# Kernel tuning notes

Measured on AMD Instinct MI355X. Metric: run time of the kernel, lower is better.

Reference implementation:

```python
import math
import jax
import jax.numpy as jnp
from jax import lax

D_MODEL = 1024
BATCH = 4
SEQ = 4096
DEPTH = 2

GRID_W = 64
CTX_LEN = 256
EPS = 1e-6
N_MOD = 6

MLA_HEADS = 4
Q_LORA = 256
KV_LORA = 128
QK_NOPE = 64
QK_ROPE = 32
V_HEAD = 64
MLA_WIDTH = MLA_HEADS * V_HEAD
MLA_SCALE = (QK_NOPE + QK_ROPE) ** -0.5
ROPE_THETA = 10000.0
Q_BLOCK = 128

SC_WIDTH = 256
SC_KERNEL = 3

SSD_HEADS = 8
SSD_HEAD_DIM = 64
SSD_WIDTH = SSD_HEADS * SSD_HEAD_DIM
SSD_GROUPS = 2
SSD_STATE = 64
SSD_CONV = 3
SSD_CHUNK = 128
SSD_GN = SSD_GROUPS * SSD_STATE
SSD_XBC = SSD_WIDTH + 2 * SSD_GN

D_MIX = MLA_WIDTH + SC_WIDTH + SSD_WIDTH
IN_MLA = Q_LORA + KV_LORA + QK_ROPE
IN_SC = 3 * SC_WIDTH
IN_SSD = SSD_WIDTH + SSD_XBC + 2 * SSD_HEADS
D_IN = IN_MLA + IN_SC + IN_SSD
D_FF = 4 * D_MODEL


def _rms_norm(x, g):
    xf = x.astype(jnp.float32)
    y = xf * lax.rsqrt(jnp.mean(xf * xf, axis=-1, keepdims=True) + EPS)
    return (y * g.astype(jnp.float32)).astype(x.dtype)


def _modulate(h, shift, scale):
    return h * (1 + scale) + shift


def _dwconv(x, w):
    k = w.shape[0]
    return lax.conv_general_dilated(
        x, w[:, None, :].astype(x.dtype), window_strides=(1,),
        padding=[(k // 2, k // 2)], dimension_numbers=('NWC', 'WIO', 'NWC'),
        feature_group_count=x.shape[-1])


def _axial_rope_tables(rows):
    half = QK_ROPE // 2
    inv_freq = ROPE_THETA ** (-jnp.arange(0, half, 2, dtype=jnp.float32) / half)
    row = jnp.repeat(jnp.arange(rows, dtype=jnp.float32), GRID_W)
    col = jnp.tile(jnp.arange(GRID_W, dtype=jnp.float32), rows)
    ang_r = row[:, None] * inv_freq
    ang_c = col[:, None] * inv_freq
    ang = jnp.concatenate([ang_r, ang_r, ang_c, ang_c], axis=-1)
    return jnp.cos(ang), jnp.sin(ang)


def _apply_rope(x, cos, sin):
    xf = x.astype(jnp.float32)
    a, b, c, d = jnp.split(xf, 4, axis=-1)
    rot = jnp.concatenate([-b, a, -d, c], axis=-1)
    return (xf * cos + rot * sin).astype(x.dtype)


def _split_in(u):
    return u[..., :IN_MLA], u[..., IN_MLA:IN_MLA + IN_SC], u[..., IN_MLA + IN_SC:]


def _mla_kv(u, kv_g, w_ukv, rope):
    b, l, _ = u.shape
    ckv = _rms_norm(u[..., Q_LORA:Q_LORA + KV_LORA], kv_g)
    kv = (ckv @ w_ukv).reshape(b, l, MLA_HEADS, QK_NOPE + V_HEAD)
    k_nope, v = kv[..., :QK_NOPE], kv[..., QK_NOPE:]
    k_rope = u[..., Q_LORA + KV_LORA:]
    if rope is not None:
        k_rope = _apply_rope(k_rope, rope[0], rope[1])
    k_rope = jnp.broadcast_to(k_rope[:, :, None, :], (b, l, MLA_HEADS, QK_ROPE))
    return jnp.concatenate([k_nope, k_rope], axis=-1), v


def _mla_q(u, q_g, w_uq, rope):
    b, l, _ = u.shape
    cq = _rms_norm(u[..., :Q_LORA], q_g)
    q = (cq @ w_uq).reshape(b, l, MLA_HEADS, QK_NOPE + QK_ROPE)
    if rope is not None:
        q_rope = _apply_rope(q[..., QK_NOPE:], rope[0][:, None, :], rope[1][:, None, :])
        q = jnp.concatenate([q[..., :QK_NOPE], q_rope], axis=-1)
    return q


def _softmax_attend(q, k, v):
    s = jnp.einsum('bqhd,bkhd->bhqk', q, k).astype(jnp.float32) * MLA_SCALE
    p = jax.nn.softmax(s, axis=-1).astype(v.dtype)
    return jnp.einsum('bhqk,bkhd->bqhd', p, v)


def _blocked_attention(q, k, v):
    b, l, h, d = q.shape
    nb = l // Q_BLOCK
    qb = q.reshape(b, nb, Q_BLOCK, h, d).transpose(1, 0, 2, 3, 4)
    o = lax.map(lambda qi: _softmax_attend(qi, k, v), qb)
    return o.transpose(1, 0, 2, 3, 4).reshape(b, l, h * V_HEAD)


def _short_conv(u, w):
    gate_b, gate_c, val = jnp.split(u, 3, axis=-1)
    return gate_b * _dwconv(gate_c * val, w)


def _segsum_exp(cs):
    t = cs.shape[-1]
    diff = cs[..., :, None] - cs[..., None, :]
    mask = jnp.tril(jnp.ones((t, t), dtype=bool))
    return jnp.exp(jnp.where(mask, diff, -jnp.inf))


def _ssd_chunked(xs, dt, a, bm, cm, h0):
    b, l, h, p = xs.shape
    nc = l // SSD_CHUNK
    rep = h // SSD_GROUPS
    f32 = jnp.float32
    xdt = (xs.astype(f32) * dt[..., None]).reshape(b, nc, SSD_CHUNK, h, p)
    bc = jnp.repeat(bm.astype(f32), rep, axis=2).reshape(b, nc, SSD_CHUNK, h, SSD_STATE)
    cc = jnp.repeat(cm.astype(f32), rep, axis=2).reshape(b, nc, SSD_CHUNK, h, SSD_STATE)
    la = (dt * a).reshape(b, nc, SSD_CHUNK, h).transpose(0, 3, 1, 2)
    cs = jnp.cumsum(la, axis=-1)
    scores = jnp.einsum('bclhn,bcshn->bhcls', cc, bc) * _segsum_exp(cs)
    y_diag = jnp.einsum('bhcls,bcshp->bclhp', scores, xdt)
    decay_states = jnp.exp(cs[..., -1:] - cs).transpose(0, 2, 3, 1)
    states = jnp.einsum('bclhn,bclhp->bchpn', bc, xdt * decay_states[..., None])
    states = jnp.concatenate([h0[:, None], states], axis=1)
    chunk_tot = jnp.pad(cs[..., -1], ((0, 0), (0, 0), (1, 0)))
    decay_chunk = _segsum_exp(jnp.cumsum(chunk_tot, axis=-1))
    new_states = jnp.einsum('bhzc,bchpn->bzhpn', decay_chunk, states)
    state_decay = jnp.exp(cs).transpose(0, 2, 3, 1)[..., None]
    y_off = jnp.einsum('bclhn,bchpn->bclhp', cc, new_states[:, :-1]) * state_decay
    y = (y_diag + y_off).reshape(b, l, h, p)
    return y, new_states[:, -1]


def _ssd_prepare(u, conv_w, conv_b, dt_bias):
    b, l, _ = u.shape
    z = u[..., :SSD_WIDTH]
    xbc = jax.nn.silu(_dwconv(u[..., SSD_WIDTH:SSD_WIDTH + SSD_XBC], conv_w) + conv_b)
    xs = xbc[..., :SSD_WIDTH].reshape(b, l, SSD_HEADS, SSD_HEAD_DIM)
    bm = xbc[..., SSD_WIDTH:SSD_WIDTH + SSD_GN].reshape(b, l, SSD_GROUPS, SSD_STATE)
    cm = xbc[..., SSD_WIDTH + SSD_GN:].reshape(b, l, SSD_GROUPS, SSD_STATE)
    dt_raw = u[..., SSD_WIDTH + SSD_XBC:].reshape(b, l, 2, SSD_HEADS).astype(jnp.float32)
    dt = jax.nn.softplus(dt_raw + dt_bias.astype(jnp.float32))
    return z, xs, bm, cm, dt


def _bidir_ssd(xs, bm, cm, dt, a, h0):
    flip = lambda t: jnp.flip(t, axis=1)
    xs2 = jnp.stack([xs, flip(xs)])
    bm2 = jnp.stack([bm, flip(bm)])
    cm2 = jnp.stack([cm, flip(cm)])
    dt2 = jnp.stack([dt[:, :, 0], flip(dt[:, :, 1])])
    y2, h_final = jax.vmap(_ssd_chunked)(xs2, dt2, a, bm2, cm2, h0)
    return y2[0] + flip(y2[1]), h_final


def _ssd_output(y, xs, z, d_skip, norm_g):
    b, l = z.shape[0], z.shape[1]
    y = (y + d_skip.astype(jnp.float32)[:, None] * xs.astype(jnp.float32)).reshape(b, l, SSD_WIDTH)
    g = (y * jax.nn.silu(z.astype(jnp.float32))).reshape(b, l, SSD_GROUPS, SSD_WIDTH // SSD_GROUPS)
    g = g * lax.rsqrt(jnp.mean(g * g, axis=-1, keepdims=True) + EPS)
    return (g.reshape(b, l, SSD_WIDTH) * norm_g.astype(jnp.float32)).astype(z.dtype)


def _ffn_sublayer(x, shift, scale, gate, p):
    h = _modulate(_rms_norm(x, p['g_pre_ffn']), shift, scale)
    f = jnp.square(jax.nn.relu(h @ p['w_ff1'])) @ p['w_ff2']
    return x + gate * _rms_norm(f, p['g_post_ffn'])


def _layer(x, xc, mod, mod_c, rope, need_ctx, p):
    sh1, sc1, g1, sh2, sc2, g2 = jnp.split(mod[:, None, :], N_MOD, axis=-1)
    csh1, csc1, cg1, csh2, csc2, cg2 = jnp.split(mod_c, N_MOD, axis=-1)
    bsz, lc = xc.shape[0], xc.shape[1]

    h = _modulate(_rms_norm(x, p['g_pre_mix']), sh1, sc1)
    hc = _modulate(_rms_norm(xc, p['g_pre_mix']), csh1, csc1)
    ua, us, um = _split_in(h @ p['w_in'])
    uca, ucs, ucm = _split_in(hc @ p['w_in'])

    k, v = _mla_kv(ua, p['mla_kv_norm'], p['w_ukv'], rope)
    kc, vc = _mla_kv(uca, p['mla_kv_norm'], p['w_ukv'], None)
    q = _mla_q(ua, p['mla_q_norm'], p['w_uq'], rope)
    y_att = _blocked_attention(q, jnp.concatenate([kc, k], axis=1), jnp.concatenate([vc, v], axis=1))

    y_sc = _short_conv(us, p['sc_conv_w'])

    a = -jnp.exp(p['ssd_a_log'].astype(jnp.float32))
    zc, xsc, bmc, cmc, dtc = _ssd_prepare(ucm, p['ssd_conv_w'], p['ssd_conv_b'], p['ssd_dt_bias'])
    z, xs, bm, cm, dt = _ssd_prepare(um, p['ssd_conv_w'], p['ssd_conv_b'], p['ssd_dt_bias'])
    h0 = jnp.zeros((2, bsz, SSD_HEADS, SSD_HEAD_DIM, SSD_STATE), jnp.float32)
    yc_scan, h_ctx = _bidir_ssd(xsc, bmc, cmc, dtc, a, h0)
    y_scan, _ = _bidir_ssd(xs, bm, cm, dt, a, h_ctx)
    y_ssd = _ssd_output(y_scan, xs, z, p['ssd_d'], p['ssd_norm'])

    y = jnp.concatenate([y_att, y_sc, y_ssd], axis=-1) @ p['w_out']
    x = x + g1 * _rms_norm(y, p['g_post_mix'])
    x = _ffn_sublayer(x, sh2, sc2, g2, p)

    if need_ctx:
        qc = _mla_q(uca, p['mla_q_norm'], p['w_uq'], None)
        yc_att = _softmax_attend(qc, kc, vc).reshape(bsz, lc, MLA_WIDTH)
        yc_sc = _short_conv(ucs, p['sc_conv_w'])
        yc_ssd = _ssd_output(yc_scan, xsc, zc, p['ssd_d'], p['ssd_norm'])
        yc = jnp.concatenate([yc_att, yc_sc, yc_ssd], axis=-1) @ p['w_out']
        xc = xc + cg1 * _rms_norm(yc, p['g_post_mix'])
        xc = _ffn_sublayer(xc, csh2, csc2, cg2, p)
    return x, xc


def setup_inputs(seed: int = 0) -> dict:
    key = jax.random.key(seed)
    k = jax.random.split(key, 25)
    f32 = jnp.float32
    L = DEPTH

    def nrm(i, shape, scale):
        return jax.random.normal(k[i], shape, f32) * scale

    def gain(i, shape):
        return 1.0 + 0.1 * jax.random.normal(k[i], shape, f32)

    dt0 = jnp.exp(jax.random.uniform(k[16], (L, 2, SSD_HEADS), f32, math.log(1e-3), math.log(1e-1)))
    return {
        'x': nrm(0, (BATCH, SEQ, D_MODEL), 1.0),
        'c': nrm(1, (BATCH, D_MODEL), 1.0),
        'ctx': nrm(2, (BATCH, CTX_LEN, D_MODEL), 1.0),
        'c_ctx': nrm(3, (D_MODEL,), 1.0),
        'w_mod': nrm(4, (L, D_MODEL, N_MOD * D_MODEL), 0.5 * D_MODEL ** -0.5),
        'b_mod': nrm(5, (L, N_MOD * D_MODEL), 0.02),
        'g_pre_mix': gain(6, (L, D_MODEL)),
        'w_in': nrm(7, (L, D_MODEL, D_IN), D_MODEL ** -0.5),
        'mla_q_norm': gain(8, (L, Q_LORA)),
        'w_uq': nrm(9, (L, Q_LORA, MLA_HEADS * (QK_NOPE + QK_ROPE)), Q_LORA ** -0.5),
        'mla_kv_norm': gain(10, (L, KV_LORA)),
        'w_ukv': nrm(11, (L, KV_LORA, MLA_HEADS * (QK_NOPE + V_HEAD)), KV_LORA ** -0.5),
        'sc_conv_w': nrm(12, (L, SC_KERNEL, SC_WIDTH), SC_KERNEL ** -0.5),
        'ssd_conv_w': nrm(13, (L, SSD_CONV, SSD_XBC), SSD_CONV ** -0.5),
        'ssd_conv_b': nrm(14, (L, SSD_XBC), 0.02),
        'ssd_a_log': jnp.log(jax.random.uniform(k[15], (L, 2, SSD_HEADS), f32, 1.0, 16.0)),
        'ssd_dt_bias': dt0 + jnp.log(-jnp.expm1(-dt0)),
        'ssd_d': gain(17, (L, SSD_HEADS)),
# ... rest of the reference not shown
```

## Files before the change

### kernel.hip

```cpp
#include <hip/hip_runtime.h>
#include <hip/hip_cooperative_groups.h>
#include <stdint.h>
#include <stdio.h>
namespace cg = cooperative_groups;

#ifndef MEGA
#define MEGA 1
#endif
#ifndef REP_GEMM
#define REP_GEMM 1
#endif
#ifndef REP_ATT
#define REP_ATT 1
#endif
#ifndef REP_SSD
#define REP_SSD 1
#endif

typedef unsigned short bf16_t;
using bf16x8 = __attribute__((ext_vector_type(8))) short;
using s16x4  = __attribute__((ext_vector_type(4))) short;
using f32x4  = __attribute__((ext_vector_type(4))) float;
using f32x16 = __attribute__((ext_vector_type(16))) float;
using u32x4  = __attribute__((ext_vector_type(4))) unsigned;
// ... 426 lines not shown
    float4 g0 = *(const float4*)(ng + lane * 8), g1 = *(const float4*)(ng + lane * 8 + 4);
    u32x4 o;
    o[0] = pack2(lo2f(v[0]) * rstd * g0.x, hi2f(v[0]) * rstd * g0.y);
    o[1] = pack2(lo2f(v[1]) * rstd * g0.z, hi2f(v[1]) * rstd * g0.w);
    o[2] = pack2(lo2f(v[2]) * rstd * g1.x, hi2f(v[2]) * rstd * g1.y);
    o[3] = pack2(lo2f(v[3]) * rstd * g1.z, hi2f(v[3]) * rstd * g1.w);
    *(u32x4*)ptr = o;
  }
}

constexpr int GST = 80;
constexpr int GBUF = 2 * 128 * GST;
template <bool GN, class Epi>
DI void gemm_tile(const bf16_t* __restrict__ A, int lda, const bf16_t* __restrict__ Bt, int K, int row0, int col0, char* smem, Epi epi, const float* __restrict__ ssq = nullptr) {
  bf16_t* S0 = (bf16_t*)smem;
  const int tid = ltid(), wid = tid >> 6, lane = tid & 63, wr = wid >> 1, wc = wid & 1, fr = lane & 15, fq = lane >> 4;
  f32x4 acc[4][4];
#pragma unroll
  for (int m = 0; m < 4; ++m)
#pragma unroll
    for (int n = 0; n < 4; ++n) acc[m][n] = f32x4{0.f, 0.f, 0.f, 0.f};
  u32x4 ra[4], rb[4];
  const int sr = tid >> 3, sp = tid & 7;
  const bf16_t* ga = A + (size_t)(row0 + sr) * lda + sp * 8;
  const bf16_t* gb = Bt + (size_t)(col0 + sr) * K + sp * 8;
  auto gload = [&](int k0) {
#pragma unroll
    for (int i = 0; i < 4; ++i) {
      ra[i] = *(const u32x4*)(ga + (size_t)(32 * i) * lda + k0);
      rb[i] = *(const u32x4*)(gb + (size_t)(32 * i) * K + k0);
    }
  };
  gload(0);
  float gs[4][2];
  if (GN) {
#pragma unroll
    for (int i = 0; i < 4; ++i) {
      const float4 s0 = *(const float4*)(ssq + (size_t)(row0 + sr + 32 * i) * 8), s1 = *(const float4*)(ssq + (size_t)(row0 + sr + 32 * i) * 8 + 4);
      gs[i][0] = rsqrtf((s0.x + s0.y + s0.z + s0.w) * (1.f / 256) + EPS);
      gs[i][1] = rsqrtf((s1.x + s1.y + s1.z + s1.w) * (1.f / 256) + EPS);
    }
  }
  auto swrite = [&](int kt) {
    if (GN && kt >= 8) {
      const int g = (kt - 8) >> 2;
#pragma unroll
      for (int i = 0; i < 4; ++i) {
        const float sc = g ? gs[i][1] : gs[i][0];
#pragma unroll
        for (int jj = 0; jj < 4; ++jj) ra[i][jj] = pack2(lo2f(ra[i][jj]) * sc, hi2f(ra[i][jj]) * sc);
      }
    }
    bf16_t* As = S0 + (kt & 1) * GBUF;
    bf16_t* Bs = As + 128 * GST;
#pragma unroll
    for (int i = 0; i < 4; ++i) {
      *(u32x4*)(As + (sr + 32 * i) * GST + sp * 8) = ra[i];
      *(u32x4*)(Bs + (sr + 32 * i) * GST + sp * 8) = rb[i];
    }
  };
  const int KT = K / 64;
  swrite(0);
  if (KT > 1) gload(64);
  __syncthreads();
  for (int kt = 0; kt < KT; ++kt) {
    const bf16_t* As = S0 + (kt & 1) * GBUF;
    const bf16_t* Bs = As + 128 * GST;
#pragma unroll
    for (int ks = 0; ks < 2; ++ks) {
      bf16x8 af[4], bfr[4];
#pragma unroll
      for (int m = 0; m < 4; ++m) af[m] = *(const bf16x8*)(As + (wr * 64 + m * 16 + fr) * GST + ks * 32 + fq * 8);
#pragma unroll
      for (int n = 0; n < 4; ++n) bfr[n] = *(const bf16x8*)(Bs + (wc * 64 + n * 16 + fr) * GST + ks * 32 + fq * 8);
#pragma unroll
      for (int m = 0; m < 4; ++m)
#pragma unroll
        for (int n = 0; n < 4; ++n) acc[m][n] = MFMA16(bfr[n], af[m], acc[m][n]);
      if (ks == 0 && kt + 1 < KT) {
        swrite(kt + 1);
        if (kt + 2 < KT) gload((kt + 2) * 64);
      }
    }
    __syncthreads();
  }
  float rsc[4];
#pragma unroll
  for (int m = 0; m < 4; ++m) rsc[m] = epi.scale(row0 + wr * 64 + m * 16 + fr);
#pragma unroll
  for (int m = 0; m < 4; ++m)
#pragma unroll
    for (int n = 0; n < 4; ++n) epi(row0 + wr * 64 + m * 16 + fr, col0 + wc * 64 + n * 16 + fq * 4, acc[m][n], rsc[m]);
}

template <class Epi>
DI void gemm_tile_glds(const bf16_t* __restrict__ A, int lda, const bf16_t* __restrict__ Bt, int ldb, int K, int row0, int col0, char* smem, Epi epi) {
  const int tid = ltid(), wid = tid >> 6, lane = tid & 63, wr = wid >> 1, wc = wid & 1, fr = lane & 15, fq = lane >> 4;
  f32x4 acc[4][4];
#pragma unroll
  for (int m = 0; m < 4; ++m)
#pragma unroll
    for (int n = 0; n < 4; ++n) acc[m][n] = f32x4{0.f, 0.f, 0.f, 0.f};
  const int crow = tid >> 3, cslot = tid & 7, cpart = cslot ^ (crow & 7);
  const bf16_t* ga = A + (size_t)(row0 + crow) * lda + cpart * 8;
  const bf16_t* gb = Bt + (size_t)(col0 + crow) * ldb + cpart * 8;
  auto issue = [&](int kt, int stage) {
    char* sa = smem + stage * 32768 + tid * 16;
#pragma unroll
    for (int i = 0; i < 4; ++i) {
      __builtin_amdgcn_global_load_lds((const unsigned*)(ga + (size_t)(32 * i) * lda + kt * 64), (__attribute__((address_space(3))) unsigned*)(sa + i * 4096), 16, 0, 0);
      __builtin_amdgcn_global_load_lds((const unsigned*)(gb + (size_t)(32 * i) * ldb + kt * 64), (__attribute__((address_space(3))) unsigned*)(sa + 16384 + i * 4096), 16, 0, 0);
    }
  };
  const int KT = K / 64;
  issue(0, 0);
  asm volatile("s_waitcnt vmcnt(0)" ::: "memory");
  __syncthreads();
  const int sw = fr & 7;
  for (int kt = 0; kt < KT; ++kt) {
    if (kt + 1 < KT) issue(kt + 1, (kt + 1) & 1);
    const char* As = smem + (kt & 1) * 32768;
    const char* Bs = As + 16384;
#pragma unroll
    for (int ks = 0; ks < 2; ++ks) {
      bf16x8 af[4], bfr[4];
      const int so = ((ks * 4 + fq) ^ sw) * 16;
#pragma unroll
      for (int m = 0; m < 4; ++m) af[m] = *(const bf16x8*)(As + (wr * 64 + m * 16 + fr) * 128 + so);
#pragma unroll
      for (int n = 0; n < 4; ++n) bfr[n] = *(const bf16x8*)(Bs + (wc * 64 + n * 16 + fr) * 128 + so);
#pragma unroll
      for (int m = 0; m < 4; ++m)
#pragma unroll
        for (int n = 0; n < 4; ++n) acc[m][n] = MFMA16(bfr[n], af[m], acc[m][n]);
    }
    asm volatile("s_waitcnt vmcnt(0)" ::: "memory");
    __syncthreads();
  }
#pragma unroll
  for (int m = 0; m < 4; ++m)
#pragma unroll
    for (int n = 0; n < 4; ++n) epi(row0 + wr * 64 + m * 16 + fr, col0 + wc * 64 + n * 16 + fq * 4, acc[m][n]);
}

constexpr int G8_HT = 128 * 64;
DI int g8_lds_byte(int r, int c) {
  int st = (r >> 4) * 2 + (c >> 5), rr = r & 15, cc = c & 31, ob = rr * 64 + cc * 2;
  return st * 1024 + (ob ^ (((ob >> 9) & 1) << 5));
}
DI void g8_stage_rc(int b, int& R, int& C) {
  int st = b / 1024, sb = b % 1024, swz = sb ^ (((sb >> 9) & 1) << 5);
  R = (st >> 1) * 16 + swz / 64; C = (st & 1) * 32 + (swz % 64) / 2;
}
template <class Epi>
DI void gemm8_tile(const bf16_t* __restrict__ A, int lda, const bf16_t* __restrict__ Bt, int ldb, int K, int brow, int bcol, char* smem, Epi epi,
                   bool first = true, bool has_next = false, int nbrow = 0, int nbcol = 0) {
  bf16_t* shm = (bf16_t*)smem;
  const int tid = ltid512();
#define G8_SA(b, h) (shm + ((b) * 2 + (h)) * G8_HT)
#define G8_SB(b, h) (shm + (4 + (b) * 2 + (h)) * G8_HT)
#define G8_STAGE(P, BASE, LD, br, kt) do { const bf16_t* _g = (BASE) + (size_t)(br) * (LD) + (size_t)(kt) * 64; \
    _Pragma("unroll") for (int _i = 0; _i < 2; ++_i) { int _b = tid * 16 + _i * 8192; int _r, _c; g8_stage_rc(_b, _r, _c); \
      __builtin_amdgcn_global_load_lds((const unsigned*)(_g + (size_t)_r * (LD) + _c), \
        (__attribute__((address_space(3))) unsigned*)((char*)(P) + _b), 16, 0, 0); } } while (0)
#define G8_LDA(dst, b, h) _Pragma("unroll") for (int m = 0; m < 4; ++m) _Pragma("unroll") for (int k = 0; k < 2; ++k) \
    dst[m][k] = *reinterpret_cast<const bf16x8*>((char*)G8_SA(b, h) + g8_lds_byte(wr * 64 + m * 16 + fr, k * 32 + fq * 8))
#define G8_LDB(dst, b, h) _Pragma("unroll") for (int n = 0; n < 2; ++n) _Pragma("unroll") for (int k = 0; k < 2; ++k) \
    dst[n][k] = *reinterpret_cast<const bf16x8*>((char*)G8_SB(b, h) + g8_lds_byte(wc * 32 + n * 16 + fr, k * 32 + fq * 8))
#define G8_MMA(ai, bj, At, Bx) do { __builtin_amdgcn_s_setprio(1); \
    _Pragma("unroll") for (int m = 0; m < 4; ++m) _Pragma("unroll") for (int n = 0; n < 2; ++n) _Pragma("unroll") for (int k = 0; k < 2; ++k) \
      acc[ai][bj][m][n] = __builtin_amdgcn_mfma_f32_16x16x32_bf16(Bx[n][k], At[m][k], acc[ai][bj][m][n], 0, 0, 0); \
    __builtin_amdgcn_s_setprio(0); } while (0)
#define G8_WAIT_V(n) asm volatile("s_waitcnt vmcnt(" #n ")" ::: "memory")
#define G8_WAIT_L(n) asm volatile("s_waitcnt lgkmcnt(" #n ")" ::: "memory")
#define G8_BAR __builtin_amdgcn_s_barrier()
#define G8_SCHED __builtin_amdgcn_sched_barrier(0)
  const int wid = tid >> 6, lane = tid & 63, wr = wid >> 2, wc = wid & 3, fr = lane & 15, fq = lane >> 4;
  f32x4 acc[2][2][4][2];
#pragma unroll
  for (int a = 0; a < 2; ++a)
#pragma unroll
    for (int b = 0; b < 2; ++b)
#pragma unroll
      for (int m = 0; m < 4; ++m)
#pragma unroll
        for (int n = 0; n < 2; ++n) acc[a][b][m][n] = f32x4{0.f, 0.f, 0.f, 0.f};
  bf16x8 At[4][2], B0[2][2], B1[2][2];
  const int nt = K / 64;
  if (first) {
    G8_STAGE(G8_SB(0, 0), Bt, ldb, bcol, 0); G8_STAGE(G8_SA(0, 0), A, lda, brow, 0);
    G8_STAGE(G8_SB(0, 1), Bt, ldb, bcol + 128, 0); G8_STAGE(G8_SA(0, 1), A, lda, brow + 128, 0);
  }
  if (wr == 1) G8_BAR;
  if (first) G8_WAIT_V(4); else G8_WAIT_V(0);
  G8_BAR;
  G8_STAGE(G8_SB(1, 0), Bt, ldb, bcol, 1); G8_STAGE(G8_SA(1, 0), A, lda, brow, 1); G8_STAGE(G8_SB(1, 1), Bt, ldb, bcol + 128, 1);
  G8_WAIT_V(6); G8_BAR;
  for (int t = 0; t < nt - 2; t += 2) {
    G8_LDB(B0, 0, 0); G8_SCHED; G8_LDA(At, 0, 0); G8_STAGE(G8_SA(1, 1), A, lda, brow + 128, t + 1);
    G8_WAIT_L(8); G8_BAR; G8_WAIT_L(0); G8_MMA(0, 0, At, B0); G8_BAR; G8_SCHED;
    G8_LDB(B1, 0, 1); G8_STAGE(G8_SB(0, 0), Bt, ldb, bcol, t + 2);
    G8_BAR; G8_WAIT_L(0); G8_MMA(0, 1, At, B1); G8_BAR;
    G8_LDA(At, 0, 1); G8_STAGE(G8_SA(0, 0), A, lda, brow, t + 2);
    G8_BAR; G8_WAIT_L(0); G8_MMA(1, 0, At, B0); G8_BAR; G8_SCHED;
    G8_STAGE(G8_SB(0, 1), Bt, ldb, bcol + 128, t + 2);
    G8_WAIT_V(6); G8_BAR; G8_MMA(1, 1, At, B1); G8_BAR;
    G8_LDB(B0, 1, 0); G8_SCHED; G8_LDA(At, 1, 0); G8_STAGE(G8_SA(0, 1), A, lda, brow + 128, t + 2);
    G8_WAIT_L(8); G8_BAR; G8_WAIT_L(0); G8_MMA(0, 0, At, B0); G8_BAR; G8_SCHED;
    G8_LDB(B1, 1, 1); G8_STAGE(G8_SB(1, 0), Bt, ldb, bcol, t + 3);
    G8_BAR; G8_WAIT_L(0); G8_MMA(0, 1, At, B1); G8_BAR;
    G8_LDA(At, 1, 1); G8_STAGE(G8_SA(1, 0), A, lda, brow, t + 3);
    G8_BAR; G8_WAIT_L(0); G8_MMA(1, 0, At, B0); G8_BAR; G8_SCHED;
    G8_STAGE(G8_SB(1, 1), Bt, ldb, bcol + 128, t + 3);
    G8_WAIT_V(6); G8_BAR; G8_MMA(1, 1, At, B1); G8_BAR;
  }
  { G8_LDB(B0, 0, 0); G8_LDA(At, 0, 0); G8_STAGE(G8_SA(1, 1), A, lda, brow + 128, nt - 1);
    G8_BAR; G8_WAIT_L(0); G8_MMA(0, 0, At, B0); G8_BAR;
    G8_LDB(B1, 0, 1); G8_BAR; G8_WAIT_L(0); G8_MMA(0, 1, At, B1); G8_BAR;
    G8_LDA(At, 0, 1); G8_WAIT_V(4); G8_BAR; G8_WAIT_L(0); G8_MMA(1, 0, At, B0); G8_MMA(1, 1, At, B1); G8_BAR; }
  { G8_LDB(B0, 1, 0); G8_LDA(At, 1, 0); G8_WAIT_V(2); G8_BAR; G8_WAIT_L(0); G8_MMA(0, 0, At, B0); G8_BAR;
    G8_LDB(B1, 1, 1); G8_WAIT_V(0); G8_BAR; G8_WAIT_L(0); G8_MMA(0, 1, At, B1); G8_BAR;
    G8_LDA(At, 1, 1); G8_BAR; G8_WAIT_L(0); G8_MMA(1, 0, At, B0); G8_MMA(1, 1, At, B1); G8_BAR; }
  if (has_next) {
    G8_STAGE(G8_SB(0, 0), Bt, ldb, nbcol, 0); G8_STAGE(G8_SA(0, 0), A, lda, nbrow, 0);
    G8_STAGE(G8_SB(0, 1), Bt, ldb, nbcol + 128, 0); G8_STAGE(G8_SA(0, 1), A, lda, nbrow + 128, 0);
  }
  if (wr == 0) G8_BAR;
  const bool odd = fq & 1;
#pragma unroll
  for (int ai = 0; ai < 2; ++ai)
#pragma unroll
    for (int bj = 0; bj < 2; ++bj)
#pragma unroll
      for (int m = 0; m < 4; ++m) {
        const int row = brow + ai * 128 + wr * 64 + m * 16 + fr, cb = bcol + bj * 128 + wc * 32;
        epi.side(row, cb + fq * 4, acc[ai][bj][m][0]);
        epi.side(row, cb + 16 + fq * 4, acc[ai][bj][m][1]);
        const u32x2 p0 = epi.pack(acc[ai][bj][m][0]), p1 = epi.pack(acc[ai][bj][m][1]);
        const u32x2 snd = odd ? p0 : p1;
        u32x2 rcv; rcv[0] = (unsigned)__shfl_xor((int)snd[0], 16); rcv[1] = (unsigned)__shfl_xor((int)snd[1], 16);
        u32x4 o;
        if (odd) { o[0] = rcv[0]; o[1] = rcv[1]; o[2] = p1[0]; o[3] = p1[1]; }
        else     { o[0] = p0[0]; o[1] = p0[1]; o[2] = rcv[0]; o[3] = rcv[1]; }
        epi.store16(row, odd ? cb + 16 + (fq - 1) * 4 : cb + fq * 4, o);
      }
  __syncthreads();
}

struct EpiBF {
  bf16_t* out; int ldo;
  DI void side(int, int, const f32x4&) const {}
  DI u32x2 pack(const f32x4& a) const { u32x2 o; o[0] = pack2(a[0], a[1]); o[1] = pack2(a[2], a[3]); return o; }
  DI void store16(int row, int col, const u32x4& v) const { *(u32x4*)(out + (size_t)row * ldo + col) = v; }
  DI float scale(int) const { return 1.f; }
  DI void operator()(int row, int col, const f32x4& a, float) const { (*this)(row, col, a); }
  DI void operator()(int row, int col, const f32x4& a) const {
    u32x2 o; o[0] = pack2(a[0], a[1]); o[1] = pack2(a[2], a[3]);
    *(u32x2*)(out + (size_t)row * ldo + col) = o;
  }
};
struct EpiRelu2 {
  bf16_t* out; int ldo;
  DI void side(int, int, const f32x4&) const {}
  DI u32x2 pack(const f32x4& a) const {
    float r0 = fmaxf(a[0], 0.f), r1 = fmaxf(a[1], 0.f), r2 = fmaxf(a[2], 0.f), r3 = fmaxf(a[3], 0.f);
    u32x2 o; o[0] = pack2(r0 * r0, r1 * r1); o[1] = pack2(r2 * r2, r3 * r3); return o;
  }
  DI void store16(int row, int col, const u32x4& v) const { *(u32x4*)(out + (size_t)row * ldo + col) = v; }
  DI void operator()(int row, int col, const f32x4& a) const {
    float r0 = fmaxf(a[0], 0.f), r1 = fmaxf(a[1], 0.f), r2 = fmaxf(a[2], 0.f), r3 = fmaxf(a[3], 0.f);
    u32x2 o; o[0] = pack2(r0 * r0, r1 * r1); o[1] = pack2(r2 * r2, r3 * r3);
    *(u32x2*)(out + (size_t)row * ldo + col) = o;
  }
};
struct EpiU {
  bf16_t* u; float* dt;
  DI void side(int row, int col, const f32x4& a) const { if (col >= U_DT && col < DIN) *(float4*)(dt + (size_t)row * 16 + col - U_DT) = make_float4(a[0], a[1], a[2], a[3]); }
  DI u32x2 pack(const f32x4& a) const { u32x2 o; o[0] = pack2(a[0], a[1]); o[1] = pack2(a[2], a[3]); return o; }
  DI void store16(int row, int col, const u32x4& v) const { if (col < DIN) *(u32x4*)(u + (size_t)row * DIN + col) = v; }
  DI void operator()(int row, int col, const f32x4& a) const {
    if (col < DIN) {
      u32x2 o; o[0] = pack2(a[0], a[1]); o[1] = pack2(a[2], a[3]);
      *(u32x2*)(u + (size_t)row * DIN + col) = o;
      if (col >= U_DT) *(float4*)(dt + (size_t)row * 16 + col - U_DT) = make_float4(a[0], a[1], a[2], a[3]);
    }
  }
};
struct EpiQ {
  bf16_t* q; const float* rs;
  DI float scale(int row) const { return rs[row * 2]; }
  DI void operator()(int row, int col, const f32x4& a, float r) const {
    u32x2 o; o[0] = pack2(a[0] * r, a[1] * r); o[1] = pack2(a[2] * r, a[3] * r);
    *(u32x2*)(q + (size_t)row * 384 + col) = o;
  }
};
struct EpiKV {
  bf16_t* kb; bf16_t* vt; const float* rs;
  DI float scale(int row) const { return rs[row * 2 + 1]; }
  DI void operator()(int row, int col, const f32x4& a, float r) const {
    int b, pos;
    if (row < ML) { b = row >> 12; pos = (row & 4095) + CTX; } else { int rr = row - ML; b = rr >> 8; pos = rr & 255; }
    const int head = col >> 7, d = col & 127;
    if (d < 64) {
      u32x2 o; o[0] = pack2(a[0] * r, a[1] * r); o[1] = pack2(a[2] * r, a[3] * r);
      *(u32x2*)(kb + ((size_t)(b * 4 + head) * LK + pos) * 96 + d) = o;
    } else {
#pragma unroll
      for (int j = 0; j < 4; ++j) vt[((size_t)(b * 4 + head) * 64 + (d - 64 + j)) * LK + pos] = f2bf(a[j] * r);
    }
  }
};

struct EpiPart {
  float* part;
  DI void operator()(int row, int col, const f32x4& a) const {
    *(float4*)(part + (size_t)(row - ML) * DM + col) = make_float4(a[0], a[1], a[2], a[3]);
  }
};
DI void phase_inproj(const Params& p, int layer, int bid, int nb, int vbid, int nvb, char* smem, char* smem_half) {
  EpiU epi{(bf16_t*)(p.ws + OFF_U), (float*)(p.ws + OFF_DT)};
  const int x = bid & 7, per = nb >> 3;
  for (int rep = 0; rep < REP_GEMM; ++rep)
  for (int q = bid >> 3; q < 85; q += per) {
    const int m = (x >> 1) * 17 + q / 5, n = 5 * (x & 1) + q % 5;
    const int q2 = q + per, m2 = (x >> 1) * 17 + q2 / 5, n2 = 5 * (x & 1) + q2 % 5;
    gemm8_tile((const bf16_t*)(p.ws + OFF_H), DM, wt_ptr(p, layer, WT_IN), 1024, 1024, m * 256, n * 256, smem, epi,
               q == (bid >> 3), q2 < 85, m2 * 256, n2 * 256);
  }
  if (layer == 0) {
    if (per == 32) {
      if ((bid >> 3) >= 21) {
        const int u = ((bid >> 3) - 21) * 8 + x;
        for (int it = 640 + 2 * u + (vbid & 1); it < WT_ITEMS; it += 176) wt_item(p, 0, it, smem_half);
      }
    } else {
      for (int it = 640 + vbid; it < WT_ITEMS; it += nvb) wt_item(p, 0, it, smem_half);
    }
  }
}
DI void phase_wout(const Params& p, int layer, int lid, int nvb, char* smem) {
  const int M = layer == 0 ? MT : ML;
  EpiBF epi{(bf16_t*)(p.ws + OFF_U), DM};
  const int x = lid & 7, per = nvb >> 3;
  for (int rep = 0; rep < REP_GEMM; ++rep)
  for (int q = lid >> 3; q < M / 128; q += per)
    gemm_tile<true>((const bf16_t*)(p.ws + OFF_H), DM, wt_ptr(p, layer, WT_OUT), 1024, ((q >> 3) * 8 + x) * 128, (q & 7) * 128, smem, epi, (const float*)(p.ws + OFF_SSQ));
}
DI void phase_ff1(const Params& p, int layer, int bid, int nb, int vbid, int nvb, char* smem, char* smem_half) {
  EpiRelu2 epi{(bf16_t*)(p.ws + OFF_F1), DFF};
  const int x = bid & 7, per = nb >> 3;
  for (int rep = 0; rep < REP_GEMM; ++rep) {
    for (int q = bid >> 3; q < 128; q += per) {
      const int m = (x >> 2) * 32 + (q >> 2), n = 4 * (x & 3) + (q & 3);
      const int q2 = q + per, m2 = (x >> 2) * 32 + (q2 >> 2), n2 = 4 * (x & 3) + (q2 & 3);
      gemm8_tile((const bf16_t*)(p.ws + OFF_H), DM, wt_ptr(p, layer, WT_FF1), 1024, 1024, m * 256, n * 256, smem, epi,
                 q == (bid >> 3), q2 < 128, m2 * 256, n2 * 256);
    }
    if (layer == 0)
      for (int it = vbid; it < (MC / 128) * 32; it += nvb)
        gemm_tile_glds((const bf16_t*)(p.ws + OFF_H), DM, wt_ptr(p, layer, WT_FF1), 1024, 1024, ML + (it / 32) * 128, (it % 32) * 128, smem_half, epi);
  }
}
DI void phase_ff2(const Params& p, int layer, int bid, int nb, int vbid, int nvb, char* smem, char* smem_half) {
  EpiBF epi{(bf16_t*)(p.ws + OFF_H), DM};
  const int x = bid & 7, per = nb >> 3;
  for (int rep = 0; rep < REP_GEMM; ++rep) {
    for (int q = bid >> 3; q < 32; q += per) {
      const int T = x * 32 + q;
      gemm8_tile((const bf16_t*)(p.ws + OFF_F1), DFF, wt_ptr(p, layer, WT_FF2), 4096, 4096, (T >> 2) * 256, (T & 3) * 256, smem, epi);
    }
    if (layer == 0)
      for (int it = vbid; it < (MC / 128) * 8 * 4; it += nvb) {
        const int tile = it >> 2, ks = it & 3;
        EpiPart ep{(float*)(p.ws + OFF_END2) + (size_t)ks * MC * DM};
        gemm_tile_glds((const bf16_t*)(p.ws + OFF_F1) + ks * 1024, DFF, wt_ptr(p, layer, WT_FF2) + ks * 1024, 4096, 1024, ML + (tile >> 3) * 128, (tile & 7) * 128, smem_half, ep);
      }
  }
}

DI int chunk_row0(int b, int tc) { return tc < 2 ? ML + b * CTX + tc * 128 : b * SEQ + (tc - 2) * 128; }
constexpr int BST = 72;
constexpr int TST = 136;
DI void load_tile_T(bf16_t* dst, const bf16_t* __restrict__ src, int ldg) {
  const int tid = ltid();
#pragma unroll
  for (int i = 0; i < 4; ++i) {
    int c = tid + 256 * i, tok = c & 127, pc = c >> 7;
    u32x4 v = *(const u32x4*)(src + (size_t)tok * ldg + pc * 8);
#pragma unroll
    for (int j = 0; j < 4; ++j) {
      dst[(pc * 8 + 2 * j) * TST + tok] = (bf16_t)(v[j] & 0xffffu);
      dst[(pc * 8 + 2 * j + 1) * TST + tok] = (bf16_t)(v[j] >> 16);
    }
  }
}
DI void chunk_scan(const Params& p, int layer, int row0, int h, float* csf, float* csb, float* dtF, float* dtB, float* tot, float*  ) {
  const int tid = ltid(), w = tid >> 6, lane = tid & 63;
  const float* DT = (const float*)(p.ws + OFF_DT);
  float v;
  if (tid < 128) {
    const float dt = DT[(size_t)(row0 + tid) * 16 + h];
    v = dt * -__expf(p.a_log[layer * 16 + h]);
    dtF[tid] = dt;
  } else {
    const int e = 255 - tid;
    const float dt = DT[(size_t)(row0 + e) * 16 + 8 + h];
    v = dt * -__expf(p.a_log[layer * 16 + 8 + h]);
    dtB[e] = dt;
  }
#pragma unroll
  for (int o = 1; o < 64; o <<= 1) { const float t = __shfl_up(v, o); if (lane >= o) v += t; }
  if (lane == 63) tot[w] = v;
  __syncthreads();
  if (w == 1) v += tot[0];
  if (w == 3) v += tot[2];
  if (tid < 128) csf[tid] = v; else csb[255 - tid] = v;
  __syncthreads();
}

DI void ssd_state_item(const Params& p, int layer, int b, int tc, int h, char* smem) {
  bf16_t* XT = (bf16_t*)smem;
  bf16_t* BT = XT + 64 * TST;
  float* csf = (float*)(BT + 64 * TST);
  float* csb = csf + 128; float* dtF = csb + 128; float* dtB = dtF + 128; float* laF = dtB + 128; float* laB = laF + 128;
  const int tid = ltid(), w = tid >> 6, lane = tid & 63, r = lane & 31, hh = lane >> 5;
  const int row0 = chunk_row0(b, tc);
  const bf16_t* XBC = (const bf16_t*)(p.ws + OFF_XBC);
  load_tile_T(XT, XBC + (size_t)row0 * 768 + h * 64, 768);
  load_tile_T(BT, XBC + (size_t)row0 * 768 + 512 + (h >> 2) * 64, 768);
  chunk_scan(p, layer, row0, h, csf, csb, dtF, dtB, laF, laB);
  __syncthreads();
  if (tid < 128) laF[tid] = dtF[tid] * __expf(csf[127] - csf[tid]);
  else { int t = tid - 128; laB[t] = dtB[t] * __expf(csb[0] - csb[t]); }
  __syncthreads();
  const int d = w >> 1, pt = w & 1;
  const float* wv = d == 0 ? laF : laB;
  f32x16 acc[2];
#pragma unroll
  for (int i = 0; i < 16; ++i) { acc[0][i] = 0.f; acc[1][i] = 0.f; }
#pragma unroll
  for (int s = 0; s < 8; ++s) {
    int l0 = 16 * s + 8 * hh;
    u32x4 xa = *(const u32x4*)(XT + (32 * pt + r) * TST + l0);
    u32x4 sa;
#pragma unroll
    for (int j = 0; j < 4; ++j) sa[j] = pack2(lo2f(xa[j]) * wv[l0 + 2 * j], hi2f(xa[j]) * wv[l0 + 2 * j + 1]);
    bf16x8 af = __builtin_bit_cast(bf16x8, sa);
#pragma unroll
    for (int nt = 0; nt < 2; ++nt) {
      bf16x8 bfr = *(const bf16x8*)(BT + (32 * nt + r) * TST + l0);
      acc[nt] = MFMA32(af, bfr, acc[nt]);
    }
  }
  bf16_t* S = (bf16_t*)(p.ws + OFF_SST) + ((((size_t)d * NB + b) * NCH + tc) * 8 + h) * 4096;
#pragma unroll
  for (int nt = 0; nt < 2; ++nt)
#pragma unroll
    for (int i = 0; i < 16; ++i) S[(32 * pt + crow(i, hh)) * 64 + 32 * nt + r] = f2bf(acc[nt][i]);
  if (tid == 0) {
    float* TD = (float*)(p.ws + OFF_TDEC);
    TD[((0 * NB + b) * NCH + tc) * 8 + h] = __expf(csf[127]);
    TD[((1 * NB + b) * NCH + tc) * 8 + h] = __expf(csb[0]);
  }
  __syncthreads();
}

DI void ssd_pass_item(const Params& p, int it) {
  const int e = it * 256 + ltid();
  const int pn2 = e & 2047, h = (e >> 11) & 7, b = (e >> 14) & 3, d = e >> 16;
  unsigned* S = (unsigned*)(p.ws + OFF_SST);
  const float* TD = (const float*)(p.ws + OFF_TDEC);
  unsigned sv[NCH]; float T[NCH];
#pragma unroll
  for (int i = 0; i < NCH; ++i) {
    int tc = d == 0 ? i : (i < 2 ? 1 - i : NCH + 1 - i);
    sv[i] = S[(((size_t)(d * NB + b) * NCH + tc) * 8 + h) * 2048 + pn2];
    T[i] = TD[((d * NB + b) * NCH + tc) * 8 + h];
  }
  float h0 = 0.f, h1 = 0.f;
#pragma unroll
  for (int i = 0; i < NCH; ++i) {
    int tc = d == 0 ? i : (i < 2 ? 1 - i : NCH + 1 - i);
    S[(((size_t)(d * NB + b) * NCH + tc) * 8 + h) * 2048 + pn2] = pack2(h0, h1);
    h0 = T[i] * h0 + lo2f(sv[i]); h1 = T[i] * h1 + hi2f(sv[i]);
  }
}

DI void ssd_out_item(const Params& p, int layer, int b, int tc, int h, char* smem) {
  bf16_t* XT = (bf16_t*)smem;
  bf16_t* Bs = XT + 64 * TST;
  float* csf = (float*)(Bs + 128 * BST);
  float* csb = csf + 128; float* dtF = csb + 128; float* dtB = dtF + 128; float* laF = dtB + 128; float* laB = laF + 128;
  const int tid = ltid(), w = tid >> 6, lane = tid & 63, r = lane & 31, hh = lane >> 5;
  const int row0 = chunk_row0(b, tc), g = h >> 2;
  const bf16_t* XBC = (const bf16_t*)(p.ws + OFF_XBC);
  load_tile_T(XT, XBC + (size_t)row0 * 768 + h * 64, 768);
#pragma unroll
  for (int i = 0; i < 4; ++i) {
    int c = tid + 256 * i, tok = c >> 3, part = c & 7;
// ... 464 lines not shown
#pragma unroll
      for (int i = 0; i < 16; ++i) { oacc[0][i] *= alpha; oacc[1][i] *= alpha; }
      m = mn;
    }
    float ps = 0.f;
#pragma unroll
    for (int k2 = 0; k2 < 4; ++k2)
#pragma unroll
      for (int i = 0; i < 16; ++i) { sacc[k2][i] = __builtin_amdgcn_exp2f(sacc[k2][i] - m); ps += sacc[k2][i]; }
    lsum += ps;
#pragma unroll
    for (int k2 = 0; k2 < 4; ++k2)
#pragma unroll
      for (int s2 = 0; s2 < 2; ++s2) {
        bf16x8 pf = pack8(sacc[k2], s2);
        const int kb0 = 32 * k2 + 16 * s2 + 4 * hh;
#pragma unroll
        for (int d = 0; d < 2; ++d) {
          u32x2 lo = *(const u32x2*)(Vc + (32 * d + r) * VS2 + kb0);
          u32x2 hi = *(const u32x2*)(Vc + (32 * d + r) * VS2 + kb0 + 8);
          u32x4 va; va[0] = lo[0]; va[1] = lo[1]; va[2] = hi[0]; va[3] = hi[1];
          oacc[d] = MFMA32(__builtin_bit_cast(bf16x8, va), pf, oacc[d]);
        }
      }
    __syncthreads();
  }
  lsum += __shfl_xor(lsum, 32);
  const float inv = 1.f / lsum;
  bf16_t* YM = (bf16_t*)(p.ws + OFF_H) + (size_t)qrow * DM + head * 64;
#pragma unroll
  for (int d = 0; d < 2; ++d)
#pragma unroll
    for (int q = 0; q < 4; ++q) {
      u32x2 o; o[0] = pack2(oacc[d][4 * q] * inv, oacc[d][4 * q + 1] * inv); o[1] = pack2(oacc[d][4 * q + 2] * inv, oacc[d][4 * q + 3] * inv);
      *(u32x2*)(YM + 32 * d + 8 * q + 4 * hh) = o;
    }
}

DI void phase_qkv(const Params& p, int layer, int bid, int nb, char* smem) {
  const int MQ = layer == 0 ? MT : ML;
  const int nq = (MQ / 128) * 3, nkv = (MT / 128) * 4, nst = NB * NCH * 8;
  const float* RS = (const float*)(p.ws + OFF_RSTD);
  EpiQ eq{(bf16_t*)(p.ws + OFF_QB), RS};
  EpiKV ekv{(bf16_t*)(p.ws + OFF_KB), (bf16_t*)(p.ws + OFF_VT), RS};
  const bf16_t* U = (const bf16_t*)(p.ws + OFF_U);
  for (int it = bid; it < nq + nkv + nst; it += nb) {
    if (it < nq) gemm_tile<false>(U, DIN, wt_ptr(p, layer, WT_UQ), 256, (it / 3) * 128, (it % 3) * 128, smem, eq);
    else if (it < nq + nkv) { int j = it - nq; gemm_tile<false>(U + U_CKV, DIN, wt_ptr(p, layer, WT_UKV), 128, (j / 4) * 128, (j % 4) * 128, smem, ekv); }
    else { int j = it - nq - nkv; for (int rep = 0; rep < REP_SSD; ++rep) ssd_state_item(p, layer, j / (NCH * 8), (j / 8) % NCH, j & 7, smem); }
  }
}
DI void phase_att(const Params& p, int layer, int bid, int nb, int vbid, int nvb, char* smem, char* sh) {
  for (int it = bid; it < 256; it += nb) {
    const int x = it & 7, j = it >> 3, bh = 2 * x + (j >> 4), qb = j & 15, b = bh >> 2, head = bh & 3;
    for (int rep = 0; rep < REP_ATT; ++rep) attn_item8b(p, b, head, b * SEQ + qb * 256, qb * 256, true, LK, smem);
  }
  for (int it = vbid; it < 512; it += nvb) ssd_pass_item(p, it);
}
DI void phase_ssdout(const Params& p, int layer, int bid, int nb, char* smem) {
  const int nout = NB * NCH * 8, nctx = layer == 0 ? 32 : 0;
  for (int it = bid; it < nout + nctx; it += nb) {
    if (it < nout) {
      int b = it / (NCH * 8), tc = (it / 8) % NCH, h = it & 7;
      if (layer == 1 && tc < 2) continue;
      for (int rep = 0; rep < REP_SSD; ++rep) ssd_out_item(p, layer, b, tc, h, smem);
    } else {
      const int j = it - nout, b = j >> 3, head = (j >> 1) & 3, qb = j & 1;
      attn_item(p, b, head, ML + b * CTX + qb * 128, qb * 128, false, CTX, smem);
    }
  }
  if (layer == 0) {
    if (nb == 512) { if (bid >= 96) for (int it = bid - 96; it < WT_ITEMS; it += 416) wt_item(p, 1, it, smem); }
    else for (int it = bid; it < WT_ITEMS; it += nb) wt_item(p, 1, it, smem);
  }
}


#define XB_TMO      128
#define XB_XCNT(j)  (256  + 64 * (j))
#define XB_XSUB(j)  (1280 + 64 * (j))
#define XB_XGEN(j)  (2304 + 64 * (j))
#define XB_TOP      3328
#define XB_TOPGEN   3392
#define XCD_BAR_WORDS 3456
#define XB_SPIN_CAP (1u << 22)
#define LAS __attribute__((address_space(3)))
DI unsigned xb_ld(unsigned* p) { return __hip_atomic_load(p, __ATOMIC_RELAXED, __HIP_MEMORY_SCOPE_AGENT); }
DI unsigned xb_add(unsigned* p, unsigned v) { return __hip_atomic_fetch_add(p, v, __ATOMIC_RELAXED, __HIP_MEMORY_SCOPE_AGENT); }
DI unsigned xb_xcc_id() { return (unsigned)__builtin_amdgcn_s_getreg((3 << 11) | 20) & 0xFu; }
#define XB_SPIN(cond, bar) do { unsigned _sp = 0; while (cond) { __builtin_amdgcn_s_sleep(1); \
    if ((++_sp & 255u) == 0u) { if (xb_ld(&(bar)[XB_TMO])) break; if (_sp > XB_SPIN_CAP) { atomicAdd(&(bar)[XB_TMO], 1u); break; } } } } while (0)
struct XcdBarrier { unsigned* bar; unsigned x; volatile LAS unsigned* st; };
DI XcdBarrier xcd_barrier_post(unsigned* bar, volatile LAS unsigned* st) {
  XcdBarrier b; b.bar = bar; b.x = xb_xcc_id(); b.st = st;
  if (threadIdx.x == 0) (void)xb_add(&bar[XB_XCNT(b.x)], 1u);
  return b;
}
DI void xcd_barrier_complete(unsigned* bar, unsigned x, unsigned& nloc, unsigned& nx) {
  const unsigned G = gridDim.x * gridDim.y * gridDim.z;
  unsigned sum, cnt, mine, sp = 0u;
  for (;;) {
    sum = 0u; cnt = 0u; mine = 0u;
#pragma unroll
    for (unsigned j = 0; j < 16; ++j) { const unsigned c = xb_ld(&bar[XB_XCNT(j)]); sum += c; cnt += (c > 0u) ? 1u : 0u; mine = (j == x) ? c : mine; }
    if (sum == G) break;
    __builtin_amdgcn_s_sleep(1);
    if ((++sp & 255u) == 0u) { if (xb_ld(&bar[XB_TMO])) break; if (sp > XB_SPIN_CAP) { atomicAdd(&bar[XB_TMO], 1u); break; } }
  }
  nloc = mine > 0u ? mine : 1u; nx = cnt > 0u ? cnt : 1u;
}
DI void xcd_barrier(const XcdBarrier& b) {
  asm volatile("s_waitcnt vmcnt(0)" ::: "memory");
  __syncthreads();
  if (threadIdx.x == 0) {
    unsigned* bar = b.bar;
    asm volatile("" : "+s"(bar));
    __builtin_amdgcn_s_waitcnt(0);
    unsigned nloc = b.st[0], nx = b.st[1];
    if (nloc == 0u) { xcd_barrier_complete(bar, b.x, nloc, nx); b.st[0] = nloc; b.st[1] = nx; }
    const unsigned old = xb_add(&bar[XB_XSUB(b.x)], 1u);
    const unsigned gen = old / nloc;
    if (old + 1u == (gen + 1u) * nloc) {
      __builtin_amdgcn_fence(__ATOMIC_RELEASE, "agent");
      asm volatile("s_waitcnt vmcnt(0)" ::: "memory");
      const unsigned og = xb_add(&bar[XB_TOP], 1u);
      const unsigned tg = og / nx;
      if (og + 1u == (tg + 1u) * nx) xb_add(&bar[XB_TOPGEN], 1u);
      else XB_SPIN(xb_ld(&bar[XB_TOPGEN]) == tg, bar);
      __builtin_amdgcn_fence(__ATOMIC_ACQUIRE, "agent");
      xb_add(&bar[XB_XGEN(b.x)], 1u);
      asm volatile("s_waitcnt vmcnt(0)" ::: "memory");
    } else {
      XB_SPIN(xb_ld(&bar[XB_XGEN(b.x)]) == gen, bar);
      __builtin_amdgcn_fence(__ATOMIC_ACQUIRE, "agent");
      asm volatile("s_waitcnt vmcnt(0)" ::: "memory");
    }
  }
  __syncthreads();
}

constexpr int SMEM_BYTES = 2 * GBUF * 2;
enum { PH_PREP0 = 0, PH_H0, PH_INPROJ, PH_PREP, PH_QKV, PH_ATT, PH_SSDOUT, PH_WOUT, PH_POSTMIX, PH_FF1, PH_FF2, PH_POSTFFN, PH_SSDNORM };

struct Ids { int bid, nb, vbid, nvb, lid; };
DI void run_phase(const Params& p, int ph, int layer, const Ids& id, char* smem, char* sh) {
  switch (ph) {
    case PH_PREP0: phase_prep0(p, id.vbid, id.nvb, sh); break;
    case PH_H0: phase_h0(p, id.vbid, id.nvb); break;
    case PH_INPROJ: phase_inproj(p, layer, id.bid, id.nb, id.vbid, id.nvb, smem, sh); break;
    case PH_PREP: phase_prep(p, layer, id.vbid, id.nvb); break;
    case PH_QKV: phase_qkv(p, layer, id.vbid, id.nvb, sh); break;
    case PH_ATT: phase_att(p, layer, id.bid, id.nb, id.vbid, id.nvb, smem, sh); break;
    case PH_SSDOUT: phase_ssdout(p, layer, id.vbid, id.nvb, sh); break;
    case PH_WOUT: phase_wout(p, layer, id.lid, id.nvb, sh); break;
    case PH_POSTMIX: phase_postmix(p, layer, id.vbid, id.nvb); break;
    case PH_FF1: phase_ff1(p, layer, id.bid, id.nb, id.vbid, id.nvb, smem, sh); break;
    case PH_FF2: phase_ff2(p, layer, id.bid, id.nb, id.vbid, id.nvb, smem, sh); break;
    case PH_POSTFFN: phase_postffn(p, layer, id.vbid, id.nvb); break;
  }
}

__global__ void __launch_bounds__(512) mega_kernel(Params p) {
  extern __shared__ __attribute__((aligned(16))) char smem[];
  cg::grid_group grid = cg::this_grid();
  if (p.ws == nullptr) grid.sync();
  const int half = __builtin_amdgcn_readfirstlane((int)(threadIdx.x >> 8));
  Ids id;
  id.bid = blockIdx.x; id.nb = gridDim.x;
  id.vbid = 2 * id.bid + half; id.nvb = 2 * id.nb;
  id.lid = (id.bid & 7) + 8 * (2 * (id.bid >> 3) + half);
  char* sh = smem + half * SMEM_BYTES;
  volatile LAS unsigned* st = (volatile LAS unsigned*)(smem + 2 * SMEM_BYTES - 16);
  if (threadIdx.x == 0) { st[0] = 0u; st[1] = 0u; st[2] = 0u; st[3] = 0u; }
  __syncthreads();
  XcdBarrier xb = xcd_barrier_post((unsigned*)(p.ws + OFF_BAR), st);
#define MK_STEP(PH, LAYER, LAST) do { \
    typedef const void* __attribute__((address_space(4))) * KArgs; \
    KArgs ka = (KArgs)__builtin_amdgcn_kernarg_segment_ptr(); \
    asm volatile("" : "+s"(ka)); \
    Params q; \
    { const void** dst = (const void**)&q; _Pragma("unroll") for (int i = 0; i < 27; ++i) dst[i] = ka[i]; } \
    run_phase(q, PH, LAYER, id, smem, sh); \
    if (!(LAST)) xcd_barrier(xb); } while (0)
  MK_STEP(PH_PREP0, 0, false);
  MK_STEP(PH_H0, 0, false);
  MK_STEP(PH_INPROJ, 0, false); MK_STEP(PH_PREP, 0, false); MK_STEP(PH_QKV, 0, false); MK_STEP(PH_ATT, 0, false); MK_STEP(PH_SSDOUT, 0, false);
  MK_STEP(PH_WOUT, 0, false); MK_STEP(PH_POSTMIX, 0, false); MK_STEP(PH_FF1, 0, false); MK_STEP(PH_FF2, 0, false); MK_STEP(PH_POSTFFN, 0, false);
  MK_STEP(PH_INPROJ, 1, false); MK_STEP(PH_PREP, 1, false); MK_STEP(PH_QKV, 1, false); MK_STEP(PH_ATT, 1, false); MK_STEP(PH_SSDOUT, 1, false);
  MK_STEP(PH_WOUT, 1, false); MK_STEP(PH_POSTMIX, 1, false); MK_STEP(PH_FF1, 1, false); MK_STEP(PH_FF2, 1, false); MK_STEP(PH_POSTFFN, 1, true);
#undef MK_STEP
}

extern "C" void kernel_launch(void* const* d_in, const int* in_sizes, int n_in, void* d_out, int out_size, void* d_ws, size_t ws_size,
                              hipStream_t stream) {
  if (ws_size < WS_NEED) { fprintf(stderr, "workspace too small: %zu < %zu\n", ws_size, (size_t)WS_NEED); return; }
  Params p{};
  const float** f = (const float**)&p;
  for (int i = 0; i < 25; ++i) f[i] = (const float*)d_in[i];
  p.out = (float*)d_out;
  p.ws = (char*)d_ws;
  static int grid_blocks = 0;
  if (!grid_blocks) {
    int dev = 0, cus = 0, per_cu = 0;
    hipGetDevice(&dev);
    hipDeviceGetAttribute(&cus, hipDeviceAttributeMultiprocessorCount, dev);
    hipFuncSetAttribute((const void*)mega_kernel, hipFuncAttributeMaxDynamicSharedMemorySize, 2 * SMEM_BYTES);
    hipOccupancyMaxActiveBlocksPerMultiprocessor(&per_cu, mega_kernel, 512, 2 * SMEM_BYTES);
    if (per_cu > 1) per_cu = 1;
    grid_blocks = cus * per_cu;
  }
  hipMemsetAsync((char*)d_ws + OFF_BAR, 0, XCD_BAR_WORDS * 4, stream);
  void* args[] = {&p};
  hipError_t e = hipLaunchCooperativeKernel((void*)mega_kernel, dim3(grid_blocks), dim3(512), args, 2 * SMEM_BYTES, stream);
  if (e != hipSuccess) fprintf(stderr, "cooperative launch failed: %s (grid %d)\n", hipGetErrorString(e), grid_blocks);
}
```

Before: 1.545 ms.

## Move output projection to 256x256 gemm8 tiles with fused per-group RMS scaling

The output-projection phase now runs on the large 256x256 block-wide gemm8 tile path for latent rows, instead of 128x128 half-block tiles. The SSD group-norm row scales are applied by rescaling the accumulators partway through the K loop, at the K boundaries where the SSD columns start and where its second group starts. Context rows in layer 0 still use the old 128-tile path. The intent is better MFMA utilisation and data reuse, at the cost of one barrier for loading the scales and fewer, larger tiles, which may hurt load balance.

```diff
diff --git a/kernel.hip b/kernel.hip
--- a/kernel.hip
+++ b/kernel.hip
@@ -602,11 +602,21 @@
   int st = b / 1024, sb = b % 1024, swz = sb ^ (((sb >> 9) & 1) << 5);
   R = (st >> 1) * 16 + swz / 64; C = (st & 1) * 32 + (swz % 64) / 2;
 }
-template <class Epi>
+template <bool GN = false, class Epi>
 DI void gemm8_tile(const bf16_t* __restrict__ A, int lda, const bf16_t* __restrict__ Bt, int ldb, int K, int brow, int bcol, char* smem, Epi epi,
-                   bool first = true, bool has_next = false, int nbrow = 0, int nbcol = 0) {
+                   bool first = true, bool has_next = false, int nbrow = 0, int nbcol = 0, const float* __restrict__ ssq = nullptr) {
   bf16_t* shm = (bf16_t*)smem;
   const int tid = ltid512();
+  float* gsl = (float*)(smem + 8 * G8_HT * 2);
+  if (GN) {
+    if (tid < 256) {
+      const float* sp = ssq + (size_t)(brow + tid) * 8;
+      const float4 s0 = *(const float4*)sp, s1 = *(const float4*)(sp + 4);
+      gsl[tid] = rsqrtf((s0.x + s0.y + s0.z + s0.w) * (1.f / 256) + EPS);
+      gsl[256 + tid] = rsqrtf((s1.x + s1.y + s1.z + s1.w) * (1.f / 256) + EPS);
+    }
+    __syncthreads();
+  }
 #define G8_SA(b, h) (shm + ((b) * 2 + (h)) * G8_HT)
 #define G8_SB(b, h) (shm + (4 + (b) * 2 + (h)) * G8_HT)
 #define G8_STAGE(P, BASE, LD, br, kt) do { const bf16_t* _g = (BASE) + (size_t)(br) * (LD) + (size_t)(kt) * 64; \
@@ -647,6 +657,19 @@
   G8_STAGE(G8_SB(1, 0), Bt, ldb, bcol, 1); G8_STAGE(G8_SA(1, 0), A, lda, brow, 1); G8_STAGE(G8_SB(1, 1), Bt, ldb, bcol + 128, 1);
   G8_WAIT_V(6); G8_BAR;
   for (int t = 0; t < nt - 2; t += 2) {
+    if (GN && (t == 8 || t == 12)) {
+#pragma unroll
+      for (int ai = 0; ai < 2; ++ai)
+#pragma unroll
+        for (int m = 0; m < 4; ++m) {
+          const int rl = ai * 128 + wr * 64 + m * 16 + fr;
+          const float f = t == 8 ? 1.f / gsl[rl] : gsl[rl] / gsl[256 + rl];
+#pragma unroll
+          for (int bj = 0; bj < 2; ++bj)
+#pragma unroll
+            for (int n = 0; n < 2; ++n) acc[ai][bj][m][n] *= f;
+        }
+    }
     G8_LDB(B0, 0, 0); G8_SCHED; G8_LDA(At, 0, 0); G8_STAGE(G8_SA(1, 1), A, lda, brow + 128, t + 1);
     G8_WAIT_L(8); G8_BAR; G8_WAIT_L(0); G8_MMA(0, 0, At, B0); G8_BAR; G8_SCHED;
     G8_LDB(B1, 0, 1); G8_STAGE(G8_SB(0, 0), Bt, ldb, bcol, t + 2);
@@ -671,6 +694,18 @@
   { G8_LDB(B0, 1, 0); G8_LDA(At, 1, 0); G8_WAIT_V(2); G8_BAR; G8_WAIT_L(0); G8_MMA(0, 0, At, B0); G8_BAR;
     G8_LDB(B1, 1, 1); G8_WAIT_V(0); G8_BAR; G8_WAIT_L(0); G8_MMA(0, 1, At, B1); G8_BAR;
     G8_LDA(At, 1, 1); G8_BAR; G8_WAIT_L(0); G8_MMA(1, 0, At, B0); G8_MMA(1, 1, At, B1); G8_BAR; }
+  if (GN) {
+#pragma unroll
+    for (int ai = 0; ai < 2; ++ai)
+#pragma unroll
+      for (int m = 0; m < 4; ++m) {
+        const float f = gsl[256 + ai * 128 + wr * 64 + m * 16 + fr];
+#pragma unroll
+        for (int bj = 0; bj < 2; ++bj)
+#pragma unroll
+          for (int n = 0; n < 2; ++n) acc[ai][bj][m][n] *= f;
+      }
+  }
   if (has_next) {
     G8_STAGE(G8_SB(0, 0), Bt, ldb, nbcol, 0); G8_STAGE(G8_SA(0, 0), A, lda, nbrow, 0);
     G8_STAGE(G8_SB(0, 1), Bt, ldb, nbcol + 128, 0); G8_STAGE(G8_SA(0, 1), A, lda, nbrow + 128, 0);
@@ -788,13 +823,20 @@
     }
   }
 }
-DI void phase_wout(const Params& p, int layer, int lid, int nvb, char* smem) {
-  const int M = layer == 0 ? MT : ML;
+DI void phase_wout(const Params& p, int layer, int bid, int nb, int vbid, int nvb, char* smem, char* smem_half) {
   EpiBF epi{(bf16_t*)(p.ws + OFF_U), DM};
-  const int x = lid & 7, per = nvb >> 3;
-  for (int rep = 0; rep < REP_GEMM; ++rep)
-  for (int q = lid >> 3; q < M / 128; q += per)
-    gemm_tile<true>((const bf16_t*)(p.ws + OFF_H), DM, wt_ptr(p, layer, WT_OUT), 1024, ((q >> 3) * 8 + x) * 128, (q & 7) * 128, smem, epi, (const float*)(p.ws + OFF_SSQ));
+  const float* ssq = (const float*)(p.ws + OFF_SSQ);
+  const int x = bid & 7, per = nb >> 3;
+  for (int rep = 0; rep < REP_GEMM; ++rep) {
+    for (int q = bid >> 3; q < 32; q += per) {
+      const int T = x * 32 + q;
+      gemm8_tile<true>((const bf16_t*)(p.ws + OFF_H), DM, wt_ptr(p, layer, WT_OUT), 1024, 1024, (T >> 2) * 256, (T & 3) * 256, smem, epi,
+                       true, false, 0, 0, ssq);
+    }
+    if (layer == 0)
+      for (int it = vbid; it < (MC / 128) * 8; it += nvb)
+        gemm_tile<true>((const bf16_t*)(p.ws + OFF_H), DM, wt_ptr(p, layer, WT_OUT), 1024, ML + (it >> 3) * 128, (it & 7) * 128, smem_half, epi, ssq);
+  }
 }
 DI void phase_ff1(const Params& p, int layer, int bid, int nb, int vbid, int nvb, char* smem, char* smem_half) {
   EpiRelu2 epi{(bf16_t*)(p.ws + OFF_F1), DFF};
@@ -1565,7 +1607,7 @@
     case PH_QKV: phase_qkv(p, layer, id.vbid, id.nvb, sh); break;
     case PH_ATT: phase_att(p, layer, id.bid, id.nb, id.vbid, id.nvb, smem, sh); break;
     case PH_SSDOUT: phase_ssdout(p, layer, id.vbid, id.nvb, sh); break;
-    case PH_WOUT: phase_wout(p, layer, id.lid, id.nvb, sh); break;
+    case PH_WOUT: phase_wout(p, layer, id.bid, id.nb, id.vbid, id.nvb, smem, sh); break;
     case PH_POSTMIX: phase_postmix(p, layer, id.vbid, id.nvb); break;
     case PH_FF1: phase_ff1(p, layer, id.bid, id.nb, id.vbid, id.nvb, smem, sh); break;
     case PH_FF2: phase_ff2(p, layer, id.bid, id.nb, id.vbid, id.nvb, smem, sh); break;
```

Measured after the change: 1.511 ms. 1.02x faster.
